# Kernel optimization log

Measured on AMD Instinct MI355X. Metric: run time of the kernel, lower is better.

The kernel has to match this reference:

```python
import math
import jax, jax.numpy as jnp
from jax import lax
import numpy as np


D_MODEL = 1024
BATCH = 32
SEQ = 2048
DEPTH = 2
DEC_BATCH = 8
DEC_SEQ = 32
PAST_LEN = 1024

CHUNK = 64
Q_BLOCK = 128
DA_HEADS = 4
DA_HD = 64
DA_QK = 2 * DA_HD
DA_VD = 2 * DA_HD
DA_WIDTH = DA_HEADS * DA_VD
M_HEADS = 4
M_HD = 128
M_WIDTH = M_HEADS * M_HD
CONV_W = 4
D_FF = -(-8 * D_MODEL // (3 * 256)) * 256
IN_SIZES = (DA_HEADS * DA_QK, DA_HEADS * DA_QK, DA_WIDTH, 2 * M_WIDTH, M_WIDTH, 2 * M_HEADS, M_WIDTH)
IN_COLS = int(sum(IN_SIZES))
IN_SPLITS = tuple(int(v) for v in np.cumsum(IN_SIZES)[:-1])
ALPHA = (2 * DEPTH) ** 0.25
BETA = (8 * DEPTH) ** -0.25
LN_EPS = 1e-5
F32 = jnp.float32


def layer_norm(x, g=None, b=None):
    xf = x.astype(F32)
    mu = xf.mean(-1, keepdims=True)
    var = jnp.mean(jnp.square(xf - mu), -1, keepdims=True)
    y = (xf - mu) * lax.rsqrt(var + LN_EPS)
    if g is not None:
        y = y * g.astype(F32) + b.astype(F32)
    return y.astype(x.dtype)


def head_norm(h, g, center):
    hf = h.astype(F32)
    if center:
        hf = hf - hf.mean(-1, keepdims=True)
    y = hf * lax.rsqrt(jnp.mean(hf * hf, -1, keepdims=True) + LN_EPS)
    return y.reshape(*h.shape[:-2], -1) * g.astype(F32)


def alibi_slopes(n):
    return jnp.asarray([2.0 ** (-8.0 * (i + 1) / n) for i in range(n)], F32)


def diff_attention(q, k, v, q_pos, k_pos, lam):
    s = jnp.einsum('bqhcd,bkhcd->bhcqk', q.astype(F32), k.astype(F32)) * (DA_HD ** -0.5)
    dist = jnp.abs(q_pos[:, None] - k_pos[None, :]).astype(F32)
    bias = -alibi_slopes(DA_HEADS)[:, None, None, None] * dist
    visible = (k_pos[None, :] // CHUNK) <= (q_pos[:, None] // CHUNK)
    s = jnp.where(visible, s + bias, -jnp.inf)
    p = jax.nn.softmax(s, axis=-1)
    w = p[:, :, 0] - lam * p[:, :, 1]
    return jnp.einsum('bhqk,bkhd->bqhd', w, v.astype(F32))


def diff_attention_prompt(q, k, v, lam):
    B, S = q.shape[0], q.shape[1]
    nblk = S // Q_BLOCK
    k_pos = jnp.arange(S)
    qb = q.reshape(B, nblk, Q_BLOCK, *q.shape[2:]).swapaxes(0, 1)

    def one_block(args):
        q_blk, i = args
        q_pos = i * Q_BLOCK + jnp.arange(Q_BLOCK)
        return diff_attention(q_blk, k, v, q_pos, k_pos, lam)

    out = lax.map(one_block, (qb, jnp.arange(nblk)))
    return out.swapaxes(0, 1).reshape(B, S, DA_HEADS, DA_VD)


def mlstm_chunk(state, inp):
    C, n, m = state
    q, k, v, ig, lf = inp
    L = q.shape[1]
    b = jnp.cumsum(lf, axis=1)
    Dm = b[:, :, None, :] - b[:, None, :, :] + ig[:, None, :, :]
    causal = jnp.tril(jnp.ones((L, L), dtype=bool))
    Dm = jnp.where(causal[None, :, :, None], Dm, -jnp.inf)
    inter = b + m[:, None, :]
    m_t = jnp.maximum(inter, Dm.max(axis=2))
    w_intra = jnp.exp(Dm - m_t[:, :, None, :])
    w_inter = jnp.exp(inter - m_t)
    qk = jnp.einsum('bthd,bshd->btsh', q, k) * w_intra
    num = jnp.einsum('btsh,bshd->bthd', qk, v) + w_inter[..., None] * jnp.einsum('bhvd,bthd->bthv', C, q)
    den = qk.sum(axis=2) + w_inter * jnp.einsum('bhd,bthd->bth', n, q)
    h = num / jnp.maximum(jnp.abs(den), jnp.exp(-m_t))[..., None]
    bL = b[:, -1]
    dec_s = bL[:, None, :] - b + ig
    m_new = jnp.maximum(bL + m, dec_s.max(axis=1))
    ws = jnp.exp(dec_s - m_new[:, None, :])
    wc = jnp.exp(bL + m - m_new)
    C_new = wc[..., None, None] * C + jnp.einsum('bsh,bshv,bshd->bhvd', ws, v, k)
    n_new = wc[..., None] * n + jnp.einsum('bsh,bshd->bhd', ws, k)
    return (C_new, n_new, m_new), h


def mlstm_prompt(q, k, v, ig, lf):
    B, S = q.shape[0], q.shape[1]
    nc = S // CHUNK

    def chunks(a):
        return a.reshape(B, nc, CHUNK, *a.shape[2:]).swapaxes(0, 1)

    init = (jnp.zeros((B, M_HEADS, M_HD, M_HD), F32), jnp.zeros((B, M_HEADS, M_HD), F32),
            jnp.zeros((B, M_HEADS), F32))
    state, h = lax.scan(mlstm_chunk, init, (chunks(q), chunks(k), chunks(v), chunks(ig), chunks(lf)))
    return h.swapaxes(0, 1).reshape(B, S, M_HEADS, M_HD), state


def causal_conv(u, buf, w, b):
    T = u.shape[1]
    full = jnp.concatenate([buf.astype(u.dtype), u], axis=1)
    y = b
    for j in range(CONV_W):
        y = y + full[:, j:j + T] * w[j]
    return jax.nn.silu(y), full[:, -(CONV_W - 1):]


def trunk_layer(x, c, layer, attend, recur, conv_buf,
                w_ada, b_ada, w_in, b_if, conv_w, conv_b, lam_p, da_norm_w, m_norm_w,
                w_br_a, w_br_b, w_gate, b_gate, w_o, ln1_g, ln1_b, w_gu, w_down, ln2_g, ln2_b):
    B, T, _ = x.shape
    mod = jnp.einsum('bd,de->be', jax.nn.silu(c), w_ada) + b_ada
    sh1, sc1, g1, sh2, sc2, g2 = jnp.split(mod[:, None, :], 6, axis=-1)
    h = layer_norm(x) * (1 + sc1) + sh1
    z = jnp.einsum('btd,de->bte', h, w_in)
    a_q, a_k, a_v, m_qk, m_v, m_if, m_o = jnp.split(z, IN_SPLITS, axis=-1)
    aq = a_q.reshape(B, T, DA_HEADS, 2, DA_HD)
    ak = a_k.reshape(B, T, DA_HEADS, 2, DA_HD)
    av = a_v.reshape(B, T, DA_HEADS, DA_VD)
    lam_init = 0.8 - 0.6 * math.exp(-0.3 * layer)
    lp = lam_p.astype(F32)
    lam = jnp.exp(jnp.sum(lp[0] * lp[1])) - jnp.exp(jnp.sum(lp[2] * lp[3])) + lam_init
    a_out = attend(aq, ak, av, lam)
    qk_c, conv_state = causal_conv(m_qk, conv_buf, conv_w, conv_b)
    mq, mk = jnp.split(qk_c, 2, axis=-1)
    mq = mq.reshape(B, T, M_HEADS, M_HD).astype(F32)
    mk = mk.reshape(B, T, M_HEADS, M_HD).astype(F32) * (M_HD ** -0.5)
    mv = m_v.reshape(B, T, M_HEADS, M_HD).astype(F32)
    gates = (m_if + b_if).astype(F32)
    ig = gates[..., :M_HEADS]
    lf = jax.nn.log_sigmoid(gates[..., M_HEADS:])
    m_out, m_state = recur(mq, mk, mv, ig, lf)
    a_n = head_norm(a_out, da_norm_w, False) * (1.0 - lam_init)
    m_n = head_norm(m_out, m_norm_w, True) * jax.nn.sigmoid(m_o.astype(F32))
    y_a = a_n.astype(x.dtype) @ w_br_a
    y_b = m_n.astype(x.dtype) @ w_br_b
    g_a, g_b = jnp.split(jax.nn.sigmoid(h @ w_gate + b_gate), 2, axis=-1)
    mix = (g_a * y_a + g_b * y_b) @ w_o
    x = layer_norm(ALPHA * x + (1 + g1) * mix, ln1_g, ln1_b)
    h2 = layer_norm(x) * (1 + sc2) + sh2
    gt, up = jnp.split(h2 @ w_gu, 2, axis=-1)
    ffn = (jax.nn.silu(gt) * up) @ w_down
    x = layer_norm(ALPHA * x + (1 + g2) * ffn, ln2_g, ln2_b)
    k_rows = ak.reshape(B, T, DA_HEADS, DA_QK)
    return x.astype(c.dtype), k_rows, av, m_state, conv_state


def setup_inputs(seed: int = 0) -> dict:
    key = jax.random.key(seed)
    ks = iter(jax.random.split(key, 48))

    def nrm(shape, s):
        return jax.random.normal(next(ks), shape, F32) * s

    col_scale = np.ones((IN_COLS,), np.float32)
    off = np.cumsum((0,) + IN_SIZES)
    col_scale[off[2]:off[3]] = BETA
    col_scale[off[4]:off[5]] = BETA
    b_if = jnp.concatenate([nrm((DEPTH, M_HEADS), 0.1),
                            jnp.broadcast_to(jnp.linspace(3.0, 6.0, M_HEADS), (DEPTH, M_HEADS)) + nrm((DEPTH, M_HEADS), 0.1)], -1)
    return {
        'x_prompt': nrm((BATCH, SEQ, D_MODEL), 1.0),
        'x_sample': nrm((DEC_BATCH, DEC_SEQ, D_MODEL), 1.0),
        'c_prompt': nrm((BATCH, D_MODEL), 1.0),
        'c_sample': nrm((DEC_BATCH, D_MODEL), 1.0),
        'cache_attn_k': nrm((DEPTH, DEC_BATCH, PAST_LEN, DA_HEADS, DA_QK), 1.0),
        'cache_attn_v': nrm((DEPTH, DEC_BATCH, PAST_LEN, DA_HEADS, DA_VD), 0.5),
        'state_mlstm_C': nrm((DEPTH, DEC_BATCH, M_HEADS, M_HD, M_HD), 0.3),
        'state_mlstm_n': nrm((DEPTH, DEC_BATCH, M_HEADS, M_HD), 0.3),
        'state_mlstm_m': nrm((DEPTH, DEC_BATCH, M_HEADS), 1.0),
        'state_mlstm_conv': nrm((DEPTH, DEC_BATCH, CONV_W - 1, 2 * M_WIDTH), 1.0),
        'w_ada': nrm((DEPTH, D_MODEL, 6 * D_MODEL), 0.2 * D_MODEL ** -0.5),
        'b_ada': nrm((DEPTH, 6 * D_MODEL), 0.01),
        'w_in': nrm((DEPTH, D_MODEL, IN_COLS), D_MODEL ** -0.5) * jnp.asarray(col_scale),
        'b_if': b_if,
        'conv_w': nrm((DEPTH, CONV_W, 2 * M_WIDTH), CONV_W ** -0.5),
        'conv_b': nrm((DEPTH, 2 * M_WIDTH), 0.01),
        'lam_p': nrm((DEPTH, 4, DA_HD), 0.1),
        'da_norm_w': 1.0 + nrm((DEPTH, DA_WIDTH), 0.02),
        'm_norm_w': 1.0 + nrm((DEPTH, M_WIDTH), 0.02),
        'w_br_a': nrm((DEPTH, DA_WIDTH, D_MODEL), BETA * DA_WIDTH ** -0.5),
        'w_br_b': nrm((DEPTH, M_WIDTH, D_MODEL), BETA * M_WIDTH ** -0.5),
        'w_gate': nrm((DEPTH, D_MODEL, 2 * D_MODEL), D_MODEL ** -0.5),
        'b_gate': nrm((DEPTH, 2 * D_MODEL), 0.01),
        'w_o': nrm((DEPTH, D_MODEL, D_MODEL), BETA * D_MODEL ** -0.5),
        'ln1_g': 1.0 + nrm((DEPTH, D_MODEL), 0.02),
        'ln1_b': nrm((DEPTH, D_MODEL), 0.01),
        'w_gu': nrm((DEPTH, D_MODEL, 2 * D_FF), D_MODEL ** -0.5),
        'w_down': nrm((DEPTH, D_FF, D_MODEL), BETA * D_FF ** -0.5),
        'ln2_g': 1.0 + nrm((DEPTH, D_MODEL), 0.02),
        'ln2_b': nrm((DEPTH, D_MODEL), 0.01),
    }


def reference(x_prompt, x_sample, c_prompt, c_sample, cache_attn_k, cache_attn_v,
              state_mlstm_C, state_mlstm_n, state_mlstm_m, state_mlstm_conv,
              w_ada, b_ada, w_in, b_if, conv_w, conv_b, lam_p, da_norm_w, m_norm_w,
              w_br_a, w_br_b, w_gate, b_gate, w_o, ln1_g, ln1_b, w_gu, w_down, ln2_g, ln2_b):
    xp, xs = x_prompt, x_sample
    Bp = xp.shape[0]
    Bs, Ts = xs.shape[0], xs.shape[1]
    P = cache_attn_k.shape[2]
    kp_l, vp_l, Cp_l, np_l, mp_l, cvp_l = [], [], [], [], [], []
    ks_l, vs_l, Cs_l, ns_l, ms_l, cvs_l = [], [], [], [], [], []
    for l in range(DEPTH):
        weights = (w_ada[l], b_ada[l], w_in[l], b_if[l], conv_w[l], conv_b[l], lam_p[l], da_norm_w[l],
                   m_norm_w[l], w_br_a[l], w_br_b[l], w_gate[l], b_gate[l], w_o[l], ln1_g[l], ln1_b[l],
                   w_gu[l], w_down[l], ln2_g[l], ln2_b[l])
        conv0 = jnp.zeros((Bp, CONV_W - 1, 2 * M_WIDTH), xp.dtype)
        xp, k_new, v_new, (C_f, n_f, m_f), cv = trunk_layer(
            xp, c_prompt, l, diff_attention_prompt, mlstm_prompt, conv0, *weights)
        kp_l.append(k_new); vp_l.append(v_new); Cp_l.append(C_f); np_l.append(n_f); mp_l.append(m_f); cvp_l.append(cv)

        ck = cache_attn_k[l].reshape(Bs, P, DA_HEADS, 2, DA_HD)
        cvv = cache_attn_v[l]

        def attend_sample(q, k, v, lam, ck=ck, cvv=cvv):
            k_all = jnp.concatenate([ck.astype(k.dtype), k], axis=1)
            v_all = jnp.concatenate([cvv.astype(v.dtype), v], axis=1)
# ... rest of the reference not shown
```

## Files before the change

kernel.hip:

```cpp
#include <hip/hip_runtime.h>
#include <hip/hip_cooperative_groups.h>
#include <cstdio>
namespace cg = cooperative_groups;

#define DI __device__ __forceinline__
typedef unsigned short u16;
using bf16x8 = __attribute__((ext_vector_type(8))) short;
using f32x16 = __attribute__((ext_vector_type(16))) float;
#define MFMA(a, b, c) __builtin_amdgcn_mfma_f32_32x32x16_bf16((a), (b), (c), 0, 0, 0)

constexpr int TOKP = 65536, TOKS = 256, TOK = 65792;
constexpr int NTHR = 512;
constexpr float LN_EPS = 1e-5f;
constexpr float ALPHA = 1.41421356237f;
constexpr float LOG2E = 1.44269504089f;

constexpr size_t WS_WT_IN   = 0;
constexpr size_t WS_WT_GATE = WS_WT_IN + 2ull * 3584 * 1024 * 2;
constexpr size_t WS_WT_BRA  = WS_WT_GATE + 2ull * 2048 * 1024 * 2;
constexpr size_t WS_WT_BRB  = WS_WT_BRA + 2ull * 1024 * 512 * 2;
constexpr size_t WS_WT_O    = WS_WT_BRB + 2ull * 1024 * 512 * 2;
constexpr size_t WS_WT_GU   = WS_WT_O + 2ull * 1024 * 1024 * 2;
constexpr size_t WS_WT_DOWN = WS_WT_GU + 2ull * 5632 * 1024 * 2;
constexpr size_t WS_MOD     = WS_WT_DOWN + 2ull * 1024 * 2816 * 2;
// ... 121 lines not shown
    G_ADV(); G_ISSUE_A();
    __builtin_amdgcn_sched_barrier(0);
    G_COMPUTE(sbase);
    __syncthreads();
    G_WRITE_B(sbase);
    G_ADV(); G_ISSUE_B();
    __builtin_amdgcn_sched_barrier(0);
    G_COMPUTE(sbase + GS_STAGE);
    __syncthreads();
  }
#undef G_ADV
#undef G_ISSUE_A
#undef G_ISSUE_B
#undef G_WRITE_A
#undef G_WRITE_B
#undef G_COMPUTE
}

DI int rot_unused_(int) { return 0; }
DI bool tile_of(int i, int MT, int NT, int& mt, int& nt) {
  const int per = gridDim.x >> 3;
  const int L = i * (int)gridDim.x + (int)(blockIdx.x & 7) * per + (int)(blockIdx.x >> 3);
  if (L >= MT * NT) return false;
  const int nig = 8 * NT, gid = L / nig, fm = gid * 8, gsz = min(MT - fm, 8), rem = L - gid * nig;
  mt = fm + rem % gsz; nt = rem / gsz;
  return true;
}


template <class PF, class EF>
DI void gemm_stream(int lda, int ldw, int K, unsigned char* smem, PF ptrs, EF epi) {
  const int tid = otid(), lane = tid & 63, w = tid >> 6;
  const int wm = w >> 2, wn = w & 3, r = lane & 31, h = lane >> 5;
  const int lrow = tid >> 3, lcc = tid & 7;
  const size_t astep = (size_t)64 * lda, bstep = (size_t)64 * ldw;
  unsigned char* sbase = smem + GS_BASE;
  const int woff = lrow * GS_STRIDE + lcc * 16;
  const int nk = K >> 6;
  const u16 *ap, *bp;
  if (!ptrs(0, ap, bp)) return;
  int it_iss = 0, kq = 0;
  bool live = true;
  uint4 s0, s1, s2, s3, s4, s5, s6, s7;
#define G_ADV() do { if (live) { if (++kq == nk) { const u16 *na_, *nb_; if (ptrs(it_iss + 1, na_, nb_)) { ++it_iss; ap = na_; bp = nb_; kq = 0; } else live = false; } \
    else { ap += 64; bp += 64; } } } while (0)
#define G_ISSUE_A() do { s0 = *(const uint4*)(ap); s1 = *(const uint4*)(ap + astep); s2 = *(const uint4*)(ap + 2 * astep); s3 = *(const uint4*)(ap + 3 * astep); \
    s4 = *(const uint4*)(bp); s5 = *(const uint4*)(bp + bstep); s6 = *(const uint4*)(bp + 2 * bstep); s7 = *(const uint4*)(bp + 3 * bstep); } while (0)
#define G_WRITE_A(sn) do { *(uint4*)((sn) + woff) = s0; *(uint4*)((sn) + woff + 64 * GS_STRIDE) = s1; *(uint4*)((sn) + woff + 128 * GS_STRIDE) = s2; \
    *(uint4*)((sn) + woff + 192 * GS_STRIDE) = s3; *(uint4*)((sn) + woff + 256 * GS_STRIDE) = s4; *(uint4*)((sn) + woff + 320 * GS_STRIDE) = s5; \
    *(uint4*)((sn) + woff + 384 * GS_STRIDE) = s6; *(uint4*)((sn) + woff + 448 * GS_STRIDE) = s7; } while (0)
  const int aoff = (wm * 128 + r) * GS_STRIDE + h * 16;
  const int boff = (256 + wn * 64 + r) * GS_STRIDE + h * 16;
#define G_COMPUTE(st) do { _Pragma("unroll") for (int ks = 0; ks < 4; ++ks) {                                              \
      bf16x8 fa[4], fb[2];                                                                                               \
      _Pragma("unroll") for (int mi = 0; mi < 4; ++mi) fa[mi] = *(const bf16x8*)((st) + aoff + mi * 32 * GS_STRIDE + ks * 32); \
      fb[0] = *(const bf16x8*)((st) + boff + ks * 32);                                                                   \
      fb[1] = *(const bf16x8*)((st) + boff + 32 * GS_STRIDE + ks * 32);                                                  \
      _Pragma("unroll") for (int mi = 0; mi < 4; ++mi) {                                                                 \
        acc[mi][0] = MFMA(fa[mi], fb[0], acc[mi][0]);                                                                    \
        acc[mi][1] = MFMA(fa[mi], fb[1], acc[mi][1]);                                                                    \
      }                                                                                                                  \
      __builtin_amdgcn_sched_barrier(0);                                                                                 \
    } } while (0)
  G_ISSUE_A();
  G_WRITE_A(sbase);
  G_ADV(); G_ISSUE_A();
  __syncthreads();
  for (int it = 0;; ++it) {
    f32x16 acc[4][2];
#pragma unroll
    for (int a = 0; a < 4; ++a)
#pragma unroll
      for (int b = 0; b < 2; ++b) zero16(acc[a][b]);
    for (int kt = 0; kt < nk; kt += 2) {
      G_WRITE_A(sbase + GS_STAGE);
      G_ADV(); G_ISSUE_A();
      __builtin_amdgcn_sched_barrier(0);
      G_COMPUTE(sbase);
      __syncthreads();
      G_WRITE_A(sbase);
      G_ADV(); G_ISSUE_A();
      __builtin_amdgcn_sched_barrier(0);
      G_COMPUTE(sbase + GS_STAGE);
      __syncthreads();
    }
    epi(it, acc);
    const u16 *da_, *db_;
    if (!ptrs(it + 1, da_, db_)) break;
  }
#undef G_ADV
#undef G_ISSUE_A
#undef G_WRITE_A
#undef G_COMPUTE
}

DI int map_row(int maptype, int s) {
  if (maptype == 1) return s < 3072 ? s : (s < 3080 ? -1 : s - 8);
  if (maptype == 2) return s < 2816 ? 2 * s : 2 * (s - 2816) + 1;
  return s;
}
DI void transpose_task(const float* __restrict__ src, int Nsrc, u16* __restrict__ dst, int dld, int maptype, int kt, int nt,
                       unsigned char* smem) {
  float* tile = (float*)(smem + 64);
  const int tid = otid();
  const int k0 = kt * 64, s0 = nt * 64;
#pragma unroll
  for (int i = 0; i < 2; ++i) {
    const int kr = (tid >> 4) + 32 * i, nc = (tid & 15) * 4;
    float4 v = make_float4(0.f, 0.f, 0.f, 0.f);
    if (s0 + nc < Nsrc) v = *(const float4*)(src + (size_t)(k0 + kr) * Nsrc + s0 + nc);
    tile[kr * 65 + nc + 0] = v.x; tile[kr * 65 + nc + 1] = v.y; tile[kr * 65 + nc + 2] = v.z; tile[kr * 65 + nc + 3] = v.w;
  }
  __syncthreads();
  {
    const int n = tid >> 3, kc = (tid & 7) * 8;
    const int s = s0 + n;
    const int dr = (s < Nsrc) ? map_row(maptype, s) : -1;
    if (dr >= 0) {
      uint4 o;
      o.x = pack2(tile[(kc + 0) * 65 + n], tile[(kc + 1) * 65 + n]);
      o.y = pack2(tile[(kc + 2) * 65 + n], tile[(kc + 3) * 65 + n]);
      o.z = pack2(tile[(kc + 4) * 65 + n], tile[(kc + 5) * 65 + n]);
      o.w = pack2(tile[(kc + 6) * 65 + n], tile[(kc + 7) * 65 + n]);
      *(uint4*)(dst + (size_t)dr * dld + k0 + kc) = o;
    }
  }
// ... 312 lines not shown
        } else if (seg == 5) {
          const float4 s0 = make_float4(sigmoidf_(v0.x), sigmoidf_(v0.y), sigmoidf_(v0.z), sigmoidf_(v0.w));
          const float4 s1 = make_float4(sigmoidf_(v1.x), sigmoidf_(v1.y), sigmoidf_(v1.z), sigmoidf_(v1.w));
          *(uint4*)((u16*)(p.ws + WS_MO) + (size_t)row * 512 + (n - 3072)) = pack8f(s0, s1);
        } else {
          const bool isk = seg == 1;
          const int nn = n - (isk ? 512 : 1024);
          float* of = p.out + (isk ? (prompt ? O_KP : O_KSM) : (prompt ? O_VP : O_VSM));
          const size_t orow = prompt ? ((size_t)l * TOKP + row) : ((size_t)l * TOKS + (row - TOKP));
          *(float4*)(of + orow * 512 + nn) = v0;
          *(float4*)(of + orow * 512 + nn + 4) = v1;
          if (isk) {
            u16* kd;
            if (prompt) kd = (u16*)(p.ws + WS_KB) + (size_t)row * 512 + nn;
            else { const int rs = row - TOKP; kd = (u16*)(p.ws + WS_KS) + ((size_t)(l * 8 + (rs >> 5)) * 1056 + 1024 + (rs & 31)) * 512 + nn; }
            *(uint4*)kd = pack8f(v0, v1);
          }
        }
      }
    }
    if (seg == 2 || seg == 3 || seg == 4) {
      __syncthreads();
      stage_tr(acc[mi][0], acc[mi][1], stg, wm, wn, r, h);
      __syncthreads();
      write_tr(p, l, m0, mi, stg, tid, seg == 2 ? 0 : (seg == 3 ? 1 : 2), n0 - (seg == 2 ? 1024 : (seg == 3 ? 1536 : 2560)));
    }
  }
  __syncthreads();
}

DI void phase_in_gate(const Params& p, int l, unsigned char* smem) {
  const int tid = otid(), lane = tid & 63, w = tid >> 6;
  const int wm = w >> 2, wn = w & 3, r = lane & 31, h = lane >> 5;
  const int lrow = tid >> 3, lcc = tid & 7, brow = 2 * (lrow & 31) + ((lrow >> 5) & 1);
  const u16* H = (const u16*)(p.ws + WS_H);
  const u16* Win = (const u16*)(p.ws + WS_WT_IN) + (size_t)l * 3584 * 1024;
  const u16* Wg = (const u16*)(p.ws + WS_WT_GATE) + (size_t)l * 2048 * 1024;
  float* stg = (float*)(smem + GS_BASE + GS_STAGE);
  const int NT = 14 + 8, MT = 257;
  auto ptrs = [&](int it, const u16*& ap, const u16*& bp) -> bool {
    int mt, nt;
    if (!tile_of(it, MT, NT, mt, nt)) return false;
    ap = H + (size_t)(mt * 256 + lrow) * 1024 + lcc * 8;
    bp = (nt < 14 ? Win + (size_t)(nt * 256 + brow) * 1024 : Wg + (size_t)((nt - 14) * 256 + brow) * 1024) + lcc * 8;
    return true;
  };
  auto epi = [&](int it, f32x16 (&acc)[4][2]) {
    int mt, nt;
    tile_of(it, MT, NT, mt, nt);
    const int m0 = mt * 256;
    if (nt < 14) {
      epi_in(p, l, m0, nt * 256, acc, smem);
    } else {
      const int n0 = (nt - 14) * 256;
      u16* G = (u16*)(p.ws + WS_G);
#pragma unroll
      for (int mi = 0; mi < 4; ++mi) {
        __syncthreads();
        stage_rm(acc[mi][0], acc[mi][1], stg, wm, wn, r, h);
        __syncthreads();
#pragma unroll
        for (int q = 0; q < 4; ++q) {
          const int cid = q * NTHR + tid, lr = cid >> 5, c8 = (cid & 31) * 8;
          float4 v0 = *(const float4*)(stg + lr * EP_LD + c8);
          float4 v1 = *(const float4*)(stg + lr * EP_LD + c8 + 4);
          const int row = grow_of(m0, mi, lr), n = n0 + c8;
          const float4 b0 = *(const float4*)(p.in[22] + l * 2048 + n);
          const float4 b1 = *(const float4*)(p.in[22] + l * 2048 + n + 4);
          v0 = make_float4(sigmoidf_(v0.x + b0.x), sigmoidf_(v0.y + b0.y), sigmoidf_(v0.z + b0.z), sigmoidf_(v0.w + b0.w));
          v1 = make_float4(sigmoidf_(v1.x + b1.x), sigmoidf_(v1.y + b1.y), sigmoidf_(v1.z + b1.z), sigmoidf_(v1.w + b1.w));
          *(uint4*)(G + (size_t)row * 2048 + n) = pack8f(v0, v1);
        }
      }
      __syncthreads();
    }
  };
  gemm_stream(1024, 1024, 1024, smem, ptrs, epi);
}

DI void phase_mix(const Params& p, int l, unsigned char* smem) {
  const int tid = otid(), lane = tid & 63, w = tid >> 6;
  const int wm = w >> 2, wn = w & 3, r = lane & 31, h = lane >> 5;
  const int lrow = tid >> 3, lcc = tid & 7, brow = 2 * (lrow & 31) + ((lrow >> 5) & 1);
  const u16* G = (const u16*)(p.ws + WS_G);
  u16* MIX = (u16*)(p.ws + WS_MIX);
  float* stg = (float*)(smem + GS_BASE + GS_STAGE);
  const int NT = 4, MT = 257;
  auto ptrs = [&](int it, const u16*& ap, const u16*& bp) -> bool {
    int mt, nt;
    if (!tile_of(it >> 1, MT, NT, mt, nt)) return false;
    const int half = it & 1;
    ap = (const u16*)(p.ws + (half ? WS_MN : WS_AN)) + (size_t)(mt * 256 + lrow) * 512 + lcc * 8;
    bp = (const u16*)(p.ws + (half ? WS_WT_BRB : WS_WT_BRA)) + (size_t)l * 1024 * 512 + (size_t)(nt * 256 + brow) * 512 + lcc * 8;
    return true;
  };
  auto epi = [&](int it, f32x16 (&acc)[4][2]) {
    int mt, nt;
    tile_of(it >> 1, MT, NT, mt, nt);
    const int half = it & 1;
    const int m0 = mt * 256, n0 = nt * 256;
#pragma unroll
    for (int mi = 0; mi < 4; ++mi) {
      __syncthreads();
      stage_rm(acc[mi][0], acc[mi][1], stg, wm, wn, r, h);
      __syncthreads();
#pragma unroll
      for (int q = 0; q < 4; ++q) {
        const int cid = q * NTHR + tid, lr = cid >> 5, c8 = (cid & 31) * 8;
        const float4 v0 = *(const float4*)(stg + lr * EP_LD + c8);
        const float4 v1 = *(const float4*)(stg + lr * EP_LD + c8 + 4);
        const int row = grow_of(m0, mi, lr), n = n0 + c8;
        const uint4 g = *(const uint4*)(G + (size_t)row * 2048 + half * 1024 + n);
        float4 o0 = make_float4(bflo(g.x) * v0.x, bfhi(g.x) * v0.y, bflo(g.y) * v0.z, bfhi(g.y) * v0.w);
        float4 o1 = make_float4(bflo(g.z) * v1.x, bfhi(g.z) * v1.y, bflo(g.w) * v1.z, bfhi(g.w) * v1.w);
        uint4* mp = (uint4*)(MIX + (size_t)row * 1024 + n);
        if (half) {
          const uint4 pr = *mp;
          o0.x += bflo(pr.x); o0.y += bfhi(pr.x); o0.z += bflo(pr.y); o0.w += bfhi(pr.y);
          o1.x += bflo(pr.z); o1.y += bfhi(pr.z); o1.z += bflo(pr.w); o1.w += bfhi(pr.w);
        }
        *mp = pack8f(o0, o1);
      }
    }
    __syncthreads();
  };
  gemm_stream(512, 512, 512, smem, ptrs, epi);
}

DI void phase_res(const Params& p, int l, int mode, unsigned char* smem) {
  const int tid = otid(), lane = tid & 63, w = tid >> 6;
  const int wm = w >> 2, wn = w & 3, r = lane & 31, h = lane >> 5;
  const int lrow = tid >> 3, lcc = tid & 7, brow = 2 * (lrow & 31) + ((lrow >> 5) & 1);
  const float* mod = (const float*)(p.ws + WS_MOD);
  float* stg = (float*)(smem + GS_BASE + GS_STAGE);
  const int NT = 4, MT = 257;
  const int K = (mode == 0) ? 1024 : 2816;
  const u16* Ab = (const u16*)(p.ws + (mode == 0 ? WS_MIX : WS_ACT));
  const u16* Wb = (mode == 0) ? (const u16*)(p.ws + WS_WT_O) + (size_t)l * 1024 * 1024 : (const u16*)(p.ws + WS_WT_DOWN) + (size_t)l * 1024 * 2816;
  const int gi = (mode == 0) ? 2 : 5;
  auto ptrs = [&](int it, const u16*& ap, const u16*& bp) -> bool {
    int mt, nt;
    if (!tile_of(it, MT, NT, mt, nt)) return false;
    ap = Ab + (size_t)(mt * 256 + lrow) * K + lcc * 8;
    bp = Wb + (size_t)(nt * 256 + brow) * K + lcc * 8;
    return true;
  };
  auto epi = [&](int it, f32x16 (&acc)[4][2]) {
    int mt, nt;
    tile_of(it, MT, NT, mt, nt);
    const int m0 = mt * 256, n0 = nt * 256;
#pragma unroll
    for (int mi = 0; mi < 4; ++mi) {
      __syncthreads();
      stage_rm(acc[mi][0], acc[mi][1], stg, wm, wn, r, h);
      __syncthreads();
#pragma unroll
      for (int q = 0; q < 8; ++q) {
        const int cid = q * NTHR + tid, lr = cid >> 6, c4 = (cid & 63) * 4;
        const float4 v = *(const float4*)(stg + lr * EP_LD + c4);
        const int row = grow_of(m0, mi, lr), n = n0 + c4;
        const int b = batch_of_row(row);
        const float4 gg = *(const float4*)(mod + ((size_t)l * 40 + b) * 6144 + gi * 1024 + n);
        float* xr = p.out + (size_t)row * 1024 + n;
        const float* xs = (mode == 0 && l == 0) ? (row < TOKP ? p.in[0] + (size_t)row * 1024 + n : p.in[1] + (size_t)(row - TOKP) * 1024 + n) : xr;
        const float4 xv = *(const float4*)xs;
        *(float4*)xr = make_float4(ALPHA * xv.x + (1.f + gg.x) * v.x, ALPHA * xv.y + (1.f + gg.y) * v.y,
                                   ALPHA * xv.z + (1.f + gg.z) * v.z, ALPHA * xv.w + (1.f + gg.w) * v.w);
      }
    }
    __syncthreads();
  };
  gemm_stream(K, K, K, smem, ptrs, epi);
}

DI void phase_gu(const Params& p, int l, unsigned char* smem) {
  const int tid = otid(), lane = tid & 63, w = tid >> 6;
  const int wm = w >> 2, wn = w & 3, r = lane & 31, h = lane >> 5;
  const int lrow = tid >> 3, lcc = tid & 7, brow = 2 * (lrow & 31) + ((lrow >> 5) & 1);
  u16* ACT = (u16*)(p.ws + WS_ACT);
  const u16* Hh = (const u16*)(p.ws + WS_H);
  const u16* Wb = (const u16*)(p.ws + WS_WT_GU) + (size_t)l * 5632 * 1024;
  float* stg = (float*)(smem + GS_BASE + GS_STAGE);
  const int NT = 22, MT = 257;
  auto ptrs = [&](int it, const u16*& ap, const u16*& bp) -> bool {
    int mt, nt;
    if (!tile_of(it, MT, NT, mt, nt)) return false;
    ap = Hh + (size_t)(mt * 256 + lrow) * 1024 + lcc * 8;
    bp = Wb + (size_t)(nt * 256 + brow) * 1024 + lcc * 8;
    return true;
  };
  auto epi = [&](int it, f32x16 (&acc)[4][2]) {
    int mt, nt;
    tile_of(it, MT, NT, mt, nt);
    const int m0 = mt * 256, n0 = nt * 256;
#pragma unroll
    for (int mi = 0; mi < 4; ++mi) {
      __syncthreads();
      stage_rm(acc[mi][0], acc[mi][1], stg, wm, wn, r, h);
      __syncthreads();
#pragma unroll
      for (int q = 0; q < 2; ++q) {
        const int cid = q * NTHR + tid, lr = cid >> 4, c16 = (cid & 15) * 16;
        const float4 v0 = *(const float4*)(stg + lr * EP_LD + c16);
        const float4 v1 = *(const float4*)(stg + lr * EP_LD + c16 + 4);
        const float4 v2 = *(const float4*)(stg + lr * EP_LD + c16 + 8);
        const float4 v3 = *(const float4*)(stg + lr * EP_LD + c16 + 12);
        const int row = grow_of(m0, mi, lr);
        uint4 o;
        o.x = pack2(siluf_(v0.x) * v0.y, siluf_(v0.z) * v0.w);
        o.y = pack2(siluf_(v1.x) * v1.y, siluf_(v1.z) * v1.w);
        o.z = pack2(siluf_(v2.x) * v2.y, siluf_(v2.z) * v2.w);
        o.w = pack2(siluf_(v3.x) * v3.y, siluf_(v3.z) * v3.w);
        *(uint4*)(ACT + (size_t)row * 2816 + (n0 >> 1) + (c16 >> 1)) = o;
      }
    }
    __syncthreads();
  };
  gemm_stream(1024, 1024, 1024, smem, ptrs, epi);
}

constexpr int AT_BASE = 64;
constexpr int AT_KBYTES = 64 * 272;
constexpr int AT_VBYTES = 128 * 136;
constexpr int AT_STAGE = AT_KBYTES + AT_VBYTES;

DI void attn_item(const Params& p, int l, int b, int head, int qt, float lam, float lam_init, unsigned char* smem) {
  const int tid = otid(), lane = tid & 63, w = tid >> 6, r = lane & 31, h = lane >> 5;
  const int comp = w & 1, rg = w >> 1;
  const bool prompt = b < 32;
  const int bs = b - 32;
  const u16* Kg = prompt ? (const u16*)(p.ws + WS_KB) + (size_t)b * 2048 * 512 : (const u16*)(p.ws + WS_KS) + (size_t)(l * 8 + bs) * 1056 * 512;
  const u16* Vg = prompt ? (const u16*)(p.ws + WS_VTP) + (size_t)b * 512 * 2048 : (const u16*)(p.ws + WS_VTS) + (size_t)(l * 8 + bs) * 512 * 1056;
  const int ldT = prompt ? 2048 : 1056;
// ... 199 lines not shown
  float* emt_s = a_s + 256;
  float* nq_s = a_s + 320;
  float* nvec = a_s + 384;
  float* scal = a_s + 512;

  const int vt = w & 3, kt0 = (w >> 2) * 2;
  f32x16 accC[2];
  float m_run = 0.f;
  if (prompt) {
    zero16(accC[0]); zero16(accC[1]);
    if (tid < 128) nvec[tid] = 0.f;
  } else {
    const float* Cs = p.in[6] + ((size_t)(l * 8 + bs) * 4 + head) * 128 * 128;
#pragma unroll
    for (int q = 0; q < 2; ++q)
#pragma unroll
      for (int g = 0; g < 4; ++g) {
        const float4 c4 = *(const float4*)(Cs + (size_t)(vt * 32 + r) * 128 + (kt0 + q) * 32 + 8 * g + 4 * h);
        accC[q][4 * g] = c4.x; accC[q][4 * g + 1] = c4.y; accC[q][4 * g + 2] = c4.z; accC[q][4 * g + 3] = c4.w;
      }
    if (tid < 128) nvec[tid] = p.in[7][((size_t)(l * 8 + bs) * 4 + head) * 128 + tid];
    m_run = p.in[8][(l * 8 + bs) * 4 + head];
  }
#pragma unroll
  for (int q = 0; q < 2; ++q)
#pragma unroll
    for (int g = 0; g < 4; ++g) {
      uint2 o; o.x = pack2(accC[q][4 * g], accC[q][4 * g + 1]); o.y = pack2(accC[q][4 * g + 2], accC[q][4 * g + 3]);
      *(uint2*)(Cbf + (vt * 32 + r) * 136 + (kt0 + q) * 32 + 8 * g + 4 * h) = o;
    }
  const float* gatesp = (const float*)(p.ws + WS_GATES);
  const int vi = w >> 1, ti = w & 1;

  for (int c = 0; c < nch; ++c) {
    const int t0 = c * 64;
    if (w == 0) {
      const int t = lane;
      float ig = -INFINITY, lf = 0.f;
      if (t < L) {
        const float* gp = gatesp + (size_t)(tokbase + t0 + t) * 8;
        ig = gp[head];
        const float fg = gp[4 + head];
        lf = fminf(fg, 0.f) - log1pf(__expf(-fabsf(fg)));
      }
      float bc = lf;
#pragma unroll
      for (int off = 1; off < 64; off <<= 1) { const float v = shidx(bc, lane - off, lane); if (lane >= off) bc += v; }
      const float a = ig - bc;
      float M = a;
#pragma unroll
      for (int off = 1; off < 64; off <<= 1) { const float v = shidx(M, lane - off, lane); if (lane >= off) M = fmaxf(M, v); }
      const float mx = fmaxf(m_run, M);
      const float bL = shidx(bc, 63, lane);
      const float mxL = shidx(mx, 63, lane);
      a_s[t] = a; mx_s[t] = mx;
      ws_s[t] = __expf(a - mxL);
      wi_s[t] = __expf(m_run - mx);
      emt_s[t] = __expf(-(bc + mx));
      if (lane == 0) scal[1] = __expf(m_run - mxL);
      m_run = bL + mxL;
    }
    const int ch2 = tid >> 1, th = tid & 1;
    const bool isk = ch2 >= 128;
    const int dd = ch2 & 127;
    const int ch = (isk ? 512 : 0) + head * 128 + dd;
    const u16* rp = qkT + (size_t)ch * T + t0 + th * 32;
    float um3 = 0.f, um2 = 0.f, um1 = 0.f;
    const bool ldrow = prompt || th == 0;
    if (prompt) {
      if (th == 1 || c > 0) {
        const uint2 pv = *(const uint2*)(rp - 4);
        um3 = bfhi(pv.x); um2 = bflo(pv.y); um1 = bfhi(pv.y);
      }
    } else if (th == 0) {
      const float* cvp = p.in[9] + (size_t)(l * 8 + bs) * 3 * 1024 + ch;
      um3 = cvp[0]; um2 = cvp[1024]; um1 = cvp[2048];
    }
    const float cw0 = p.in[14][(l * 4 + 0) * 1024 + ch], cw1 = p.in[14][(l * 4 + 1) * 1024 + ch];
    const float cw2 = p.in[14][(l * 4 + 2) * 1024 + ch], cw3 = p.in[14][(l * 4 + 3) * 1024 + ch];
    const float cb = p.in[15][l * 1024 + ch];
    __syncthreads();
    {
      u16* dstrm = (isk ? ksm : qs) + (th * 32) * 136 + dd;
      const float oscale = isk ? 0.08838834764831845f : 1.f;
#pragma unroll 1
      for (int i = 0; i < 4; ++i) {
        uint4 uu = make_uint4(0, 0, 0, 0);
        if (ldrow) uu = *(const uint4*)(rp + i * 8);
        float u[8];
        u[0] = bflo(uu.x); u[1] = bfhi(uu.x); u[2] = bflo(uu.y); u[3] = bfhi(uu.y);
        u[4] = bflo(uu.z); u[5] = bfhi(uu.z); u[6] = bflo(uu.w); u[7] = bfhi(uu.w);
        float y[8];
#pragma unroll
        for (int e = 0; e < 8; ++e) {
          const float x3 = (e >= 3) ? u[e - 3] : (e == 0 ? um3 : (e == 1 ? um2 : um1));
          const float x2 = (e >= 2) ? u[e - 2] : (e == 0 ? um2 : um1);
          const float x1 = (e >= 1) ? u[e - 1] : um1;
          const float yy = cb + cw0 * x3 + cw1 * x2 + cw2 * x1 + cw3 * u[e];
          y[e] = siluf_(yy) * oscale;
        }
        um3 = u[5]; um2 = u[6]; um1 = u[7];
#pragma unroll
        for (int e = 0; e < 8; ++e) dstrm[(i * 8 + e) * 136] = f2bf(y[e]);
        if (isk) {
          const float4 w0 = *(const float4*)(ws_s + th * 32 + i * 8);
          const float4 w1 = *(const float4*)(ws_s + th * 32 + i * 8 + 4);
          uint4 o;
          o.x = pack2(y[0] * w0.x, y[1] * w0.y); o.y = pack2(y[2] * w0.z, y[3] * w0.w);
          o.z = pack2(y[4] * w1.x, y[5] * w1.y); o.w = pack2(y[6] * w1.z, y[7] * w1.w);
          *(uint4*)(kTw + dd * 72 + th * 32 + i * 8) = o;
        }
      }
#pragma unroll
      for (int i = 0; i < 2; ++i) {
        const int id = tid + 512 * i, row = id >> 3, cc = id & 7;
        uint4 vv = make_uint4(0, 0, 0, 0);
        if (prompt || cc < 4) vv = *(const uint4*)(vTg + (size_t)(head * 128 + row) * T + t0 + cc * 8);
        *(uint4*)(vT + row * 72 + cc * 8) = vv;
      }
    }
    __syncthreads();
    {
      const int t = tid >> 3, part = tid & 7;
      const uint4 q0 = *(const uint4*)(qs + t * 136 + part * 16);
      const uint4 q1 = *(const uint4*)(qs + t * 136 + part * 16 + 8);
      const float* nv = nvec + part * 16;
      float s = bflo(q0.x) * nv[0] + bfhi(q0.x) * nv[1] + bflo(q0.y) * nv[2] + bfhi(q0.y) * nv[3]
              + bflo(q0.z) * nv[4] + bfhi(q0.z) * nv[5] + bflo(q0.w) * nv[6] + bfhi(q0.w) * nv[7]
              + bflo(q1.x) * nv[8] + bfhi(q1.x) * nv[9] + bflo(q1.y) * nv[10] + bfhi(q1.y) * nv[11]
              + bflo(q1.z) * nv[12] + bfhi(q1.z) * nv[13] + bflo(q1.w) * nv[14] + bfhi(q1.w) * nv[15];
      s += shx(s, 1, lane); s += shx(s, 2, lane); s += shx(s, 4, lane);
      if (part == 0) nq_s[t] = s;
    }
    f32x16 accS[2], accO;
    zero16(accS[0]); zero16(accS[1]); zero16(accO);
    {
#pragma unroll
      for (int ks = 0; ks < 8; ++ks) {
        const bf16x8 qfr = *(const bf16x8*)(qs + (ti * 32 + r) * 136 + ks * 16 + h * 8);
        const bf16x8 k0 = *(const bf16x8*)(ksm + r * 136 + ks * 16 + h * 8);
        accS[0] = MFMA(k0, qfr, accS[0]);
        if (ti == 1) {
          const bf16x8 k1 = *(const bf16x8*)(ksm + (32 + r) * 136 + ks * 16 + h * 8);
          accS[1] = MFMA(k1, qfr, accS[1]);
        }
        const bf16x8 cf = *(const bf16x8*)(Cbf + (vi * 32 + r) * 136 + ks * 16 + h * 8);
        accO = MFMA(cf, qfr, accO);
      }
    }
    const int tcol = ti * 32 + r;
    const float mxt = mx_s[tcol];
// ... 246 lines not shown
```

Baseline: 9.054 ms.

## Restructure streaming GEMM into triple-buffered half-K pipeline with split barriers

The shared GEMM mainloop now stages 32-wide K slices in three LDS slots, using raw s_barrier with lgkmcnt waits and staggered warp-group barriers in place of full __syncthreads with 64-wide double buffering. Per-thread load offsets are precomputed and the per-phase pointer lambdas return only tile bases. Epilogue loops are de-unrolled to reduce register pressure. Separately, the mLSTM chunk loop prefetches the next chunk's gates and issues q/k/v global loads early to hide latency. Risks include barrier ordering errors and a loss of cross-tile prefetch at tile boundaries.

```diff
diff --git a/kernel.hip b/kernel.hip
--- a/kernel.hip
+++ b/kernel.hip
@@ -177,66 +177,87 @@
 DI void gemm_stream(int lda, int ldw, int K, unsigned char* smem, PF ptrs, EF epi) {
   const int tid = otid(), lane = tid & 63, w = tid >> 6;
   const int wm = w >> 2, wn = w & 3, r = lane & 31, h = lane >> 5;
-  const int lrow = tid >> 3, lcc = tid & 7;
-  const size_t astep = (size_t)64 * lda, bstep = (size_t)64 * ldw;
   unsigned char* sbase = smem + GS_BASE;
-  const int woff = lrow * GS_STRIDE + lcc * 16;
-  const int nk = K >> 6;
-  const u16 *ap, *bp;
-  if (!ptrs(0, ap, bp)) return;
-  int it_iss = 0, kq = 0;
-  bool live = true;
-  uint4 s0, s1, s2, s3, s4, s5, s6, s7;
-#define G_ADV() do { if (live) { if (++kq == nk) { const u16 *na_, *nb_; if (ptrs(it_iss + 1, na_, nb_)) { ++it_iss; ap = na_; bp = nb_; kq = 0; } else live = false; } \
-    else { ap += 64; bp += 64; } } } while (0)
-#define G_ISSUE_A() do { s0 = *(const uint4*)(ap); s1 = *(const uint4*)(ap + astep); s2 = *(const uint4*)(ap + 2 * astep); s3 = *(const uint4*)(ap + 3 * astep); \
-    s4 = *(const uint4*)(bp); s5 = *(const uint4*)(bp + bstep); s6 = *(const uint4*)(bp + 2 * bstep); s7 = *(const uint4*)(bp + 3 * bstep); } while (0)
-#define G_WRITE_A(sn) do { *(uint4*)((sn) + woff) = s0; *(uint4*)((sn) + woff + 64 * GS_STRIDE) = s1; *(uint4*)((sn) + woff + 128 * GS_STRIDE) = s2; \
-    *(uint4*)((sn) + woff + 192 * GS_STRIDE) = s3; *(uint4*)((sn) + woff + 256 * GS_STRIDE) = s4; *(uint4*)((sn) + woff + 320 * GS_STRIDE) = s5; \
-    *(uint4*)((sn) + woff + 384 * GS_STRIDE) = s6; *(uint4*)((sn) + woff + 448 * GS_STRIDE) = s7; } while (0)
-  const int aoff = (wm * 128 + r) * GS_STRIDE + h * 16;
-  const int boff = (256 + wn * 64 + r) * GS_STRIDE + h * 16;
-#define G_COMPUTE(st) do { _Pragma("unroll") for (int ks = 0; ks < 4; ++ks) {                                              \
-      bf16x8 fa[4], fb[2];                                                                                               \
-      _Pragma("unroll") for (int mi = 0; mi < 4; ++mi) fa[mi] = *(const bf16x8*)((st) + aoff + mi * 32 * GS_STRIDE + ks * 32); \
-      fb[0] = *(const bf16x8*)((st) + boff + ks * 32);                                                                   \
-      fb[1] = *(const bf16x8*)((st) + boff + 32 * GS_STRIDE + ks * 32);                                                  \
-      _Pragma("unroll") for (int mi = 0; mi < 4; ++mi) {                                                                 \
-        acc[mi][0] = MFMA(fa[mi], fb[0], acc[mi][0]);                                                                    \
-        acc[mi][1] = MFMA(fa[mi], fb[1], acc[mi][1]);                                                                    \
-      }                                                                                                                  \
-      __builtin_amdgcn_sched_barrier(0);                                                                                 \
-    } } while (0)
-  G_ISSUE_A();
-  G_WRITE_A(sbase);
-  G_ADV(); G_ISSUE_A();
-  __syncthreads();
+  constexpr int HS = 80, SLOT = 512 * HS;
+  const int lrow4 = tid >> 2, lc4 = tid & 3;
+  const int woff = lrow4 * HS + lc4 * 16;
+  const int nh = K >> 5;
+  const int brow4 = ((lrow4 >> 6) * 64) + 2 * (lrow4 & 31) + ((lrow4 >> 5) & 1);
+  const unsigned oa0 = (unsigned)(lrow4 * lda + lc4 * 8) * 2u, oa1 = oa0 + (unsigned)(128 * lda) * 2u;
+  const unsigned ob0 = (unsigned)(brow4 * ldw + lc4 * 8) * 2u, ob1 = ob0 + (unsigned)(128 * ldw) * 2u;
+  const int aoff = (wm * 128 + r) * HS + h * 16;
+  const int boff = (256 + wn * 64 + r) * HS + h * 16;
+#define RAWBAR() do { asm volatile("s_waitcnt lgkmcnt(0)" ::: "memory"); __builtin_amdgcn_s_barrier(); asm volatile("" ::: "memory"); } while (0)
+#define BAR0() do { asm volatile("" ::: "memory"); __builtin_amdgcn_s_barrier(); asm volatile("" ::: "memory"); } while (0)
   for (int it = 0;; ++it) {
+    const char *ap, *bp;
+    {
+      const u16 *ta, *tb;
+      if (!ptrs(it, ta, tb)) break;
+      ap = (const char*)ta; bp = (const char*)tb;
+    }
     f32x16 acc[4][2];
 #pragma unroll
     for (int a = 0; a < 4; ++a)
 #pragma unroll
       for (int b = 0; b < 2; ++b) zero16(acc[a][b]);
-    for (int kt = 0; kt < nk; kt += 2) {
-      G_WRITE_A(sbase + GS_STAGE);
-      G_ADV(); G_ISSUE_A();
+    uint4 s0, s1, s2, s3, u0, u1, u2, u3;
+    int kn = 0;
+#define H_ADV() do { const int adv = (kn + 1 < nh) ? 64 : 0; ap += adv; bp += adv; ++kn; } while (0)
+#define H_ISSUE_A() do { s0 = *(const uint4*)(ap + oa0); s1 = *(const uint4*)(ap + oa1); s2 = *(const uint4*)(bp + ob0); s3 = *(const uint4*)(bp + ob1); } while (0)
+#define H_ISSUE_B() do { u0 = *(const uint4*)(ap + oa0); u1 = *(const uint4*)(ap + oa1); u2 = *(const uint4*)(bp + ob0); u3 = *(const uint4*)(bp + ob1); } while (0)
+#define H_WRITE_A(sl) do { *(uint4*)((sl) + woff) = s0; *(uint4*)((sl) + woff + 128 * HS) = s1; *(uint4*)((sl) + woff + 256 * HS) = s2; *(uint4*)((sl) + woff + 384 * HS) = s3; } while (0)
+#define H_WRITE_B(sl) do { *(uint4*)((sl) + woff) = u0; *(uint4*)((sl) + woff + 128 * HS) = u1; *(uint4*)((sl) + woff + 256 * HS) = u2; *(uint4*)((sl) + woff + 384 * HS) = u3; } while (0)
+#define H_READ(sl) do { _Pragma("unroll") for (int ks = 0; ks < 2; ++ks) {                                        \
+      _Pragma("unroll") for (int mi = 0; mi < 4; ++mi) fa[ks][mi] = *(const bf16x8*)((sl) + aoff + mi * 32 * HS + ks * 32); \
+      fb[ks][0] = *(const bf16x8*)((sl) + boff + ks * 32);                                                        \
+      fb[ks][1] = *(const bf16x8*)((sl) + boff + 32 * HS + ks * 32); } } while (0)
+#define H_MMA() do { _Pragma("unroll") for (int ks = 0; ks < 2; ++ks) { _Pragma("unroll") for (int mi = 0; mi < 4; ++mi) {  \
+      acc[mi][0] = MFMA(fa[ks][mi], fb[ks][0], acc[mi][0]);                                                       \
+      acc[mi][1] = MFMA(fa[ks][mi], fb[ks][1], acc[mi][1]); } } } while (0)
+    H_ISSUE_A(); H_ADV(); H_ISSUE_B();
+    H_WRITE_A(sbase);
+    H_WRITE_B(sbase + SLOT);
+    H_ADV(); H_ISSUE_A(); H_ADV(); H_ISSUE_B();
+    __syncthreads();
+    if (wm == 1) BAR0();
+    int rs = 0, ws = 2;
+#pragma unroll 1
+    for (int hh = 0; hh < nh; hh += 2) {
+      bf16x8 fa[2][4], fb[2][2];
+      H_READ(sbase + rs * SLOT);
+      H_WRITE_A(sbase + ws * SLOT);
+      H_ADV(); H_ISSUE_A();
       __builtin_amdgcn_sched_barrier(0);
-      G_COMPUTE(sbase);
-      __syncthreads();
-      G_WRITE_A(sbase);
-      G_ADV(); G_ISSUE_A();
+      RAWBAR();
       __builtin_amdgcn_sched_barrier(0);
-      G_COMPUTE(sbase + GS_STAGE);
-      __syncthreads();
-    }
+      H_MMA();
+      __builtin_amdgcn_sched_barrier(0);
+      BAR0();
+      rs = (rs == 2) ? 0 : rs + 1; ws = (ws == 2) ? 0 : ws + 1;
+      H_READ(sbase + rs * SLOT);
+      H_WRITE_B(sbase + ws * SLOT);
+      H_ADV(); H_ISSUE_B();
+      __builtin_amdgcn_sched_barrier(0);
+      RAWBAR();
+      __builtin_amdgcn_sched_barrier(0);
+      H_MMA();
+      __builtin_amdgcn_sched_barrier(0);
+      BAR0();
+      rs = (rs == 2) ? 0 : rs + 1; ws = (ws == 2) ? 0 : ws + 1;
+    }
+    if (wm == 0) BAR0();
     epi(it, acc);
-    const u16 *da_, *db_;
-    if (!ptrs(it + 1, da_, db_)) break;
-  }
-#undef G_ADV
-#undef G_ISSUE_A
-#undef G_WRITE_A
-#undef G_COMPUTE
+#undef H_ADV
+#undef H_ISSUE_A
+#undef H_ISSUE_B
+#undef H_WRITE_A
+#undef H_WRITE_B
+#undef H_READ
+#undef H_MMA
+  }
+#undef RAWBAR
+#undef BAR0
 }
 
 DI int map_row(int maptype, int s) {
@@ -615,7 +636,6 @@
 DI void phase_in_gate(const Params& p, int l, unsigned char* smem) {
   const int tid = otid(), lane = tid & 63, w = tid >> 6;
   const int wm = w >> 2, wn = w & 3, r = lane & 31, h = lane >> 5;
-  const int lrow = tid >> 3, lcc = tid & 7, brow = 2 * (lrow & 31) + ((lrow >> 5) & 1);
   const u16* H = (const u16*)(p.ws + WS_H);
   const u16* Win = (const u16*)(p.ws + WS_WT_IN) + (size_t)l * 3584 * 1024;
   const u16* Wg = (const u16*)(p.ws + WS_WT_GATE) + (size_t)l * 2048 * 1024;
@@ -624,11 +644,13 @@
   auto ptrs = [&](int it, const u16*& ap, const u16*& bp) -> bool {
     int mt, nt;
     if (!tile_of(it, MT, NT, mt, nt)) return false;
-    ap = H + (size_t)(mt * 256 + lrow) * 1024 + lcc * 8;
-    bp = (nt < 14 ? Win + (size_t)(nt * 256 + brow) * 1024 : Wg + (size_t)((nt - 14) * 256 + brow) * 1024) + lcc * 8;
+    ap = H + (size_t)(mt * 256) * 1024;
+    bp = (nt < 14 ? Win + (size_t)(nt * 256) * 1024 : Wg + (size_t)((nt - 14) * 256) * 1024);
     return true;
   };
   auto epi = [&](int it, f32x16 (&acc)[4][2]) {
+    const int tid = otid(), lane = tid & 63, w = tid >> 6;
+    const int wm = w >> 2, wn = w & 3, r = lane & 31, h = lane >> 5;
     int mt, nt;
     tile_of(it, MT, NT, mt, nt);
     const int m0 = mt * 256;
@@ -642,7 +664,7 @@
         __syncthreads();
         stage_rm(acc[mi][0], acc[mi][1], stg, wm, wn, r, h);
         __syncthreads();
-#pragma unroll
+#pragma unroll 1
         for (int q = 0; q < 4; ++q) {
           const int cid = q * NTHR + tid, lr = cid >> 5, c8 = (cid & 31) * 8;
           float4 v0 = *(const float4*)(stg + lr * EP_LD + c8);
@@ -664,7 +686,6 @@
 DI void phase_mix(const Params& p, int l, unsigned char* smem) {
   const int tid = otid(), lane = tid & 63, w = tid >> 6;
   const int wm = w >> 2, wn = w & 3, r = lane & 31, h = lane >> 5;
-  const int lrow = tid >> 3, lcc = tid & 7, brow = 2 * (lrow & 31) + ((lrow >> 5) & 1);
   const u16* G = (const u16*)(p.ws + WS_G);
   u16* MIX = (u16*)(p.ws + WS_MIX);
   float* stg = (float*)(smem + GS_BASE + GS_STAGE);
@@ -673,11 +694,13 @@
     int mt, nt;
     if (!tile_of(it >> 1, MT, NT, mt, nt)) return false;
     const int half = it & 1;
-    ap = (const u16*)(p.ws + (half ? WS_MN : WS_AN)) + (size_t)(mt * 256 + lrow) * 512 + lcc * 8;
-    bp = (const u16*)(p.ws + (half ? WS_WT_BRB : WS_WT_BRA)) + (size_t)l * 1024 * 512 + (size_t)(nt * 256 + brow) * 512 + lcc * 8;
+    ap = (const u16*)(p.ws + (half ? WS_MN : WS_AN)) + (size_t)(mt * 256) * 512;
+    bp = (const u16*)(p.ws + (half ? WS_WT_BRB : WS_WT_BRA)) + (size_t)l * 1024 * 512 + (size_t)(nt * 256) * 512;
     return true;
   };
   auto epi = [&](int it, f32x16 (&acc)[4][2]) {
+    const int tid = otid(), lane = tid & 63, w = tid >> 6;
+    const int wm = w >> 2, wn = w & 3, r = lane & 31, h = lane >> 5;
     int mt, nt;
     tile_of(it >> 1, MT, NT, mt, nt);
     const int half = it & 1;
@@ -687,7 +710,7 @@
       __syncthreads();
       stage_rm(acc[mi][0], acc[mi][1], stg, wm, wn, r, h);
       __syncthreads();
-#pragma unroll
+#pragma unroll 1
       for (int q = 0; q < 4; ++q) {
         const int cid = q * NTHR + tid, lr = cid >> 5, c8 = (cid & 31) * 8;
         const float4 v0 = *(const float4*)(stg + lr * EP_LD + c8);
@@ -713,7 +736,6 @@
 DI void phase_res(const Params& p, int l, int mode, unsigned char* smem) {
   const int tid = otid(), lane = tid & 63, w = tid >> 6;
   const int wm = w >> 2, wn = w & 3, r = lane & 31, h = lane >> 5;
-  const int lrow = tid >> 3, lcc = tid & 7, brow = 2 * (lrow & 31) + ((lrow >> 5) & 1);
   const float* mod = (const float*)(p.ws + WS_MOD);
   float* stg = (float*)(smem + GS_BASE + GS_STAGE);
   const int NT = 4, MT = 257;
@@ -724,11 +746,13 @@
   auto ptrs = [&](int it, const u16*& ap, const u16*& bp) -> bool {
     int mt, nt;
     if (!tile_of(it, MT, NT, mt, nt)) return false;
-    ap = Ab + (size_t)(mt * 256 + lrow) * K + lcc * 8;
-    bp = Wb + (size_t)(nt * 256 + brow) * K + lcc * 8;
+    ap = Ab + (size_t)(mt * 256) * K;
+    bp = Wb + (size_t)(nt * 256) * K;
     return true;
   };
   auto epi = [&](int it, f32x16 (&acc)[4][2]) {
+    const int tid = otid(), lane = tid & 63, w = tid >> 6;
+    const int wm = w >> 2, wn = w & 3, r = lane & 31, h = lane >> 5;
     int mt, nt;
     tile_of(it, MT, NT, mt, nt);
     const int m0 = mt * 256, n0 = nt * 256;
@@ -737,7 +761,7 @@
       __syncthreads();
       stage_rm(acc[mi][0], acc[mi][1], stg, wm, wn, r, h);
       __syncthreads();
-#pragma unroll
+#pragma unroll 1
       for (int q = 0; q < 8; ++q) {
         const int cid = q * NTHR + tid, lr = cid >> 6, c4 = (cid & 63) * 4;
         const float4 v = *(const float4*)(stg + lr * EP_LD + c4);
@@ -759,7 +783,6 @@
 DI void phase_gu(const Params& p, int l, unsigned char* smem) {
   const int tid = otid(), lane = tid & 63, w = tid >> 6;
   const int wm = w >> 2, wn = w & 3, r = lane & 31, h = lane >> 5;
-  const int lrow = tid >> 3, lcc = tid & 7, brow = 2 * (lrow & 31) + ((lrow >> 5) & 1);
   u16* ACT = (u16*)(p.ws + WS_ACT);
   const u16* Hh = (const u16*)(p.ws + WS_H);
   const u16* Wb = (const u16*)(p.ws + WS_WT_GU) + (size_t)l * 5632 * 1024;
@@ -768,11 +791,13 @@
   auto ptrs = [&](int it, const u16*& ap, const u16*& bp) -> bool {
     int mt, nt;
     if (!tile_of(it, MT, NT, mt, nt)) return false;
-    ap = Hh + (size_t)(mt * 256 + lrow) * 1024 + lcc * 8;
-    bp = Wb + (size_t)(nt * 256 + brow) * 1024 + lcc * 8;
+    ap = Hh + (size_t)(mt * 256) * 1024;
+    bp = Wb + (size_t)(nt * 256) * 1024;
     return true;
   };
   auto epi = [&](int it, f32x16 (&acc)[4][2]) {
+    const int tid = otid(), lane = tid & 63, w = tid >> 6;
+    const int wm = w >> 2, wn = w & 3, r = lane & 31, h = lane >> 5;
     int mt, nt;
     tile_of(it, MT, NT, mt, nt);
     const int m0 = mt * 256, n0 = nt * 256;
@@ -781,7 +806,7 @@
       __syncthreads();
       stage_rm(acc[mi][0], acc[mi][1], stg, wm, wn, r, h);
       __syncthreads();
-#pragma unroll
+#pragma unroll 1
       for (int q = 0; q < 2; ++q) {
         const int cid = q * NTHR + tid, lr = cid >> 4, c16 = (cid & 15) * 16;
         const float4 v0 = *(const float4*)(stg + lr * EP_LD + c16);
@@ -1047,16 +1072,24 @@
   const float* gatesp = (const float*)(p.ws + WS_GATES);
   const int vi = w >> 1, ti = w & 1;
 
+  float ig_n = -INFINITY, fg_n = 0.f;
+  if (w == 0 && lane < L) {
+    const float* gp = gatesp + (size_t)(tokbase + lane) * 8;
+    ig_n = gp[head]; fg_n = gp[4 + head];
+  }
   for (int c = 0; c < nch; ++c) {
     const int t0 = c * 64;
     if (w == 0) {
       const int t = lane;
       float ig = -INFINITY, lf = 0.f;
       if (t < L) {
-        const float* gp = gatesp + (size_t)(tokbase + t0 + t) * 8;
-        ig = gp[head];
-        const float fg = gp[4 + head];
+        ig = ig_n;
+        const float fg = fg_n;
         lf = fminf(fg, 0.f) - log1pf(__expf(-fabsf(fg)));
+        if (c + 1 < nch) {
+          const float* gp = gatesp + (size_t)(tokbase + t0 + 64 + t) * 8;
+          ig_n = gp[head]; fg_n = gp[4 + head];
+        }
       }
       float bc = lf;
 #pragma unroll
@@ -1082,6 +1115,15 @@
     const u16* rp = qkT + (size_t)ch * T + t0 + th * 32;
     float um3 = 0.f, um2 = 0.f, um1 = 0.f;
     const bool ldrow = prompt || th == 0;
+    uint4 uu0 = make_uint4(0, 0, 0, 0), uu1 = uu0, uu2 = uu0, uu3 = uu0, vv0 = uu0, vv1 = uu0;
+    if (ldrow) { uu0 = *(const uint4*)(rp); uu1 = *(const uint4*)(rp + 8); uu2 = *(const uint4*)(rp + 16); uu3 = *(const uint4*)(rp + 24); }
+    {
+      const int row = tid >> 3, cc = tid & 7;
+      if (prompt || cc < 4) {
+        vv0 = *(const uint4*)(vTg + (size_t)(head * 128 + row) * T + t0 + cc * 8);
+        vv1 = *(const uint4*)(vTg + (size_t)(head * 128 + row + 64) * T + t0 + cc * 8);
+      }
+    }
     if (prompt) {
       if (th == 1 || c > 0) {
         const uint2 pv = *(const uint2*)(rp - 4);
@@ -1098,10 +1140,9 @@
     {
       u16* dstrm = (isk ? ksm : qs) + (th * 32) * 136 + dd;
       const float oscale = isk ? 0.08838834764831845f : 1.f;
-#pragma unroll 1
+#pragma unroll
       for (int i = 0; i < 4; ++i) {
-        uint4 uu = make_uint4(0, 0, 0, 0);
-        if (ldrow) uu = *(const uint4*)(rp + i * 8);
+        const uint4 uu = (i == 0) ? uu0 : (i == 1 ? uu1 : (i == 2 ? uu2 : uu3));
         float u[8];
         u[0] = bflo(uu.x); u[1] = bfhi(uu.x); u[2] = bflo(uu.y); u[3] = bfhi(uu.y);
         u[4] = bflo(uu.z); u[5] = bfhi(uu.z); u[6] = bflo(uu.w); u[7] = bfhi(uu.w);
@@ -1126,12 +1167,10 @@
           *(uint4*)(kTw + dd * 72 + th * 32 + i * 8) = o;
         }
       }
-#pragma unroll
-      for (int i = 0; i < 2; ++i) {
-        const int id = tid + 512 * i, row = id >> 3, cc = id & 7;
-        uint4 vv = make_uint4(0, 0, 0, 0);
-        if (prompt || cc < 4) vv = *(const uint4*)(vTg + (size_t)(head * 128 + row) * T + t0 + cc * 8);
-        *(uint4*)(vT + row * 72 + cc * 8) = vv;
+      {
+        const int row = tid >> 3, cc = tid & 7;
+        *(uint4*)(vT + row * 72 + cc * 8) = vv0;
+        *(uint4*)(vT + (row + 64) * 72 + cc * 8) = vv1;
       }
     }
     __syncthreads();
```

Result: faster. 8.552 ms (-5.6%).
